# Optimization experiments

Measured on AMD Instinct MI355X. Metric: run time of the kernel, lower is better.

The kernel has to match this reference:

```python
import math
import jax, jax.numpy as jnp
from jax import lax

D_MODEL = 1024
BATCH = 32
SEQ = 256
DEPTH = 4
DEC_BATCH = 8
DEC_SEQ = 2048

GRID_W = 64
N_EVEN = (DEPTH + 1) // 2
N_ODD = DEPTH // 2
N_DIR = 2
N_MOD = 6
D_FF = 4 * D_MODEL
EPS = 1e-6
POS_BASE = 10000.0
D_A = D_MODEL // 2
S5_GROUP = 16
G_A = D_A // S5_GROUP
P_A = 64
D_B = D_MODEL // 2
H_B = 4
DK_B = D_B // H_B
DV_B = D_B // H_B
CHUNK = 64
CONV_K = 4
CONV_LEFT = (CONV_K - 1) // 2
D_RNN = D_MODEL
LRU_BLOCKS = 4
LRU_BS = D_RNN // LRU_BLOCKS
LRU_C = 8.0
IN_EVEN = 2 * D_A + 4 * D_B + 2 * N_DIR * H_B
IN_ODD = 2 * D_RNN


def rms_norm(x, g):
    xf = x.astype(jnp.float32)
    y = xf * lax.rsqrt(jnp.mean(xf * xf, axis=-1, keepdims=True) + EPS)
    return y * g.astype(jnp.float32)


def modulate(h, shift, scale):
    return h * (1.0 + scale) + shift


def split_cols(x, sizes):
    out, start = [], 0
    for s in sizes:
        out.append(x[..., start:start + s])
        start += s
    return out


def l2norm(x):
    return x * lax.rsqrt(jnp.sum(x * x, axis=-1, keepdims=True) + EPS)


def grid_sincos(n_tokens):
    f32 = jnp.float32
    rows = n_tokens // GRID_W
    row = jnp.repeat(jnp.arange(rows, dtype=f32), GRID_W)
    col = jnp.tile(jnp.arange(GRID_W, dtype=f32), rows)
    n_freq = D_MODEL // 4
    omega = POS_BASE ** (-jnp.arange(n_freq, dtype=f32) / n_freq)
    ar = row[:, None] * omega
    ac = col[:, None] * omega
    return jnp.concatenate([jnp.sin(ar), jnp.cos(ar), jnp.sin(ac), jnp.cos(ac)], axis=-1)


def dwconv_centred(x, w, b):
    L = x.shape[1]
    xp = jnp.pad(x, ((0, 0), (CONV_LEFT, CONV_K - 1 - CONV_LEFT), (0, 0)))
    out = b.astype(jnp.float32)
    for j in range(CONV_K):
        out = out + xp[:, j:j + L] * w[j].astype(jnp.float32)
    return out


def _real_combine(l, r):
    a_l, b_l = l
    a_r, b_r = r
    return a_l * a_r, a_r * b_l + b_r


def linear_scan(a, b, h0, reverse):
    a_cum, h = lax.associative_scan(_real_combine, (a, b), axis=1, reverse=reverse)
    h = h + a_cum * h0[:, None]
    final = h[:, 0] if reverse else h[:, -1]
    return h, final


def _complex_combine(l, r):
    ar_l, ai_l, br_l, bi_l = l
    ar_r, ai_r, br_r, bi_r = r
    return (ar_l * ar_r - ai_l * ai_r,
            ar_l * ai_r + ai_l * ar_r,
            ar_r * br_l - ai_r * bi_l + br_r,
            ar_r * bi_l + ai_r * br_l + bi_r)


def complex_scan(a_re, a_im, b_re, b_im, h0_re, h0_im, reverse):
    A_re, A_im, h_re, h_im = lax.associative_scan(
        _complex_combine, (a_re, a_im, b_re, b_im), axis=1, reverse=reverse)
    h0r = h0_re[:, None]
    h0i = h0_im[:, None]
    h_re = h_re + A_re * h0r - A_im * h0i
    h_im = h_im + A_re * h0i + A_im * h0r
    if reverse:
        return h_re, h_im, h_re[:, 0], h_im[:, 0]
    return h_re, h_im, h_re[:, -1], h_im[:, -1]


def s5_mixer(u, z, lam_re, lam_im, log_dt, b_re, b_im, c_re, c_im, d_skip, h0_re, h0_im):
    f32 = jnp.float32
    bsz, L, _ = u.shape
    uf = u.astype(f32)
    ug = uf.reshape(bsz, L, G_A, S5_GROUP)
    bu_re = jnp.einsum('blgc,gpc->blgp', ug, b_re.astype(f32))
    bu_im = jnp.einsum('blgc,gpc->blgp', ug, b_im.astype(f32))
    y = uf * d_skip.astype(f32)
    finals_re, finals_im = [], []
    for d in range(N_DIR):
        lr = lam_re[d].astype(f32)
        li = lam_im[d].astype(f32)
        dt = jnp.exp(log_dt[d].astype(f32))[:, None]
        mag = jnp.exp(lr * dt)
        ar = mag * jnp.cos(li * dt)
        ai = mag * jnp.sin(li * dt)
        den = lr * lr + li * li
        fr = ((ar - 1.0) * lr + ai * li) / den
        fi = (ai * lr - (ar - 1.0) * li) / den
        br = fr * bu_re - fi * bu_im
        bi = fr * bu_im + fi * bu_re
        shape = br.shape
        h_re, h_im, f_re, f_im = complex_scan(
            jnp.broadcast_to(ar, shape), jnp.broadcast_to(ai, shape), br, bi,
            h0_re[:, d].astype(f32), h0_im[:, d].astype(f32), reverse=(d == 1))
        y = y + (jnp.einsum('blgp,gcp->blgc', h_re, c_re.astype(f32))
                 - jnp.einsum('blgp,gcp->blgc', h_im, c_im.astype(f32))).reshape(bsz, L, D_A)
        finals_re.append(f_re)
        finals_im.append(f_im)
    out = jax.nn.gelu(y) * jax.nn.sigmoid(z.astype(f32))
    return out, jnp.stack(finals_re, axis=1), jnp.stack(finals_im, axis=1)


def gated_delta_chunked(q, k, v, beta, g, S0):
    bsz, L, H, _ = q.shape
    dv = v.shape[-1]
    n = L // CHUNK

    def to_chunks(t):
        return t.reshape(bsz, n, CHUNK, H, -1).transpose(1, 0, 3, 2, 4)

    qc, kc, vc = to_chunks(q), to_chunks(k), to_chunks(v)
    bc = beta.reshape(bsz, n, CHUNK, H).transpose(1, 0, 3, 2)
    gc = jnp.cumsum(g.reshape(bsz, n, CHUNK, H).transpose(1, 0, 3, 2), axis=-1)
    idx = jnp.arange(CHUNK)
    incl = idx[:, None] >= idx[None, :]
    strict = idx[:, None] > idx[None, :]
    decay = jnp.exp(jnp.where(incl, gc[..., :, None] - gc[..., None, :], -jnp.inf))
    kb = kc * bc[..., None]
    vb = vc * bc[..., None]
    lmat = jnp.where(strict, jnp.einsum('nbhcd,nbhed->nbhce', kb, kc) * decay, 0.0)
    a_mat = lmat + jnp.eye(CHUNK, dtype=lmat.dtype)
    rhs = jnp.concatenate([vb, kb * jnp.exp(gc)[..., None]], axis=-1)
    sol = lax.linalg.triangular_solve(a_mat, rhs, left_side=True, lower=True, unit_diagonal=True)
    u_c, w_c = sol[..., :dv], sol[..., dv:]
    qk = jnp.where(incl, jnp.einsum('nbhcd,nbhed->nbhce', qc, kc) * decay, 0.0)

    def step(S, xs):
        q_i, k_i, u_i, w_i, g_i, qk_i = xs
        v_new = u_i - jnp.einsum('bhck,bhkv->bhcv', w_i, S)
        o_i = (jnp.einsum('bhck,bhkv->bhcv', q_i * jnp.exp(g_i)[..., None], S)
               + jnp.einsum('bhce,bhev->bhcv', qk_i, v_new))
        g_last = g_i[..., -1:]
        S = (S * jnp.exp(g_last)[..., None]
             + jnp.einsum('bhck,bhcv->bhkv', k_i * jnp.exp(g_last - g_i)[..., None], v_new))
        return S, o_i

    S_fin, o = lax.scan(step, S0, (qc, kc, u_c, w_c, gc, qk))
    o = o.transpose(1, 0, 3, 2, 4).reshape(bsz, L, H, dv)
    return o, S_fin


def gdn_mixer(q, k, v, z, a_raw, b_raw, conv_w, conv_b, a_log, dt_bias, o_norm, S0):
    f32 = jnp.float32
    bsz, L, _ = q.shape
    qkv = jax.nn.silu(dwconv_centred(jnp.concatenate([q, k, v], axis=-1).astype(f32), conv_w, conv_b))
    qh, kh, vh = split_cols(qkv, (D_B, D_B, D_B))
    qh = l2norm(qh.reshape(bsz, L, H_B, DK_B)) * (DK_B ** -0.5)
    kh = l2norm(kh.reshape(bsz, L, H_B, DK_B))
    vh = vh.reshape(bsz, L, H_B, DV_B)
    a_raw = a_raw.astype(f32).reshape(bsz, L, N_DIR, H_B)
    b_raw = b_raw.astype(f32).reshape(bsz, L, N_DIR, H_B)
    o = 0.0
    finals = []
    for d in range(N_DIR):
        beta = jax.nn.sigmoid(b_raw[:, :, d])
        g = -jnp.exp(a_log[d].astype(f32)) * jax.nn.softplus(a_raw[:, :, d] + dt_bias[d].astype(f32))
        s0 = S0[:, d].astype(f32)
        if d == 0:
            o_d, s_d = gated_delta_chunked(qh, kh, vh, beta, g, s0)
        else:
            rev = lambda t: jnp.flip(t, axis=1)
            o_d, s_d = gated_delta_chunked(rev(qh), rev(kh), rev(vh), rev(beta), rev(g), s0)
            o_d = rev(o_d)
        o = o + o_d
        finals.append(s_d)
    o = rms_norm(o, o_norm) * jax.nn.silu(z.astype(f32).reshape(bsz, L, H_B, DV_B))
    return o.reshape(bsz, L, D_B), jnp.stack(finals, axis=1)


def rglru_mixer(xb, yb, conv_w, conv_b, w_r, b_r, w_i, b_i, lam, h0):
    f32 = jnp.float32
    bsz, L, _ = xb.shape
    x = dwconv_centred(xb.astype(f32), conv_w, conv_b)
    xblk = x.reshape(bsz, L, LRU_BLOCKS, LRU_BS)
    h_sum = 0.0
    finals = []
    for d in range(N_DIR):
        r = jax.nn.sigmoid(jnp.einsum('blni,nij->blnj', xblk, w_r[d].astype(f32)).reshape(bsz, L, D_RNN)
                           + b_r[d].astype(f32))
        i = jax.nn.sigmoid(jnp.einsum('blni,nij->blnj', xblk, w_i[d].astype(f32)).reshape(bsz, L, D_RNN)
                           + b_i[d].astype(f32))
        log_a = -LRU_C * r * jax.nn.softplus(-lam[d].astype(f32))
        a = jnp.exp(log_a)
        b = jnp.sqrt(-jnp.expm1(2.0 * log_a)) * (i * x)
        h, h_fin = linear_scan(a, b, h0[:, d].astype(f32), reverse=(d == 1))
        h_sum = h_sum + h
        finals.append(h_fin)
    return h_sum * jax.nn.gelu(yb.astype(f32)), jnp.stack(finals, axis=1)


def trunk(x, mod, s5_re0, s5_im0, delta0, lru0, p):
    dtype = x.dtype
    fin_re, fin_im, fin_delta, fin_lru = [], [], [], []
    for l in range(DEPTH):
        sh_m, sc_m, gt_m, sh_f, sc_f, gt_f = jnp.split(mod[l][:, None, :], N_MOD, axis=-1)
        h = modulate(rms_norm(x, p['norm_mix_pre'][l]), sh_m, sc_m)
        if l % 2 == 0:
            e = l // 2
            u_a, z_a, q, k, v, z_b, a_raw, b_raw = split_cols(
                h @ p['w_in_even'][e], (D_A, D_A, D_B, D_B, D_B, D_B, N_DIR * H_B, N_DIR * H_B))
            y_a, f_re, f_im = s5_mixer(u_a, z_a, p['s5_lam_re'][e], p['s5_lam_im'][e], p['s5_log_dt'][e],
                                       p['s5_b_re'][e], p['s5_b_im'][e], p['s5_c_re'][e], p['s5_c_im'][e],
# ... rest of the reference not shown
```

## Files before the change

### kernel.hip

```cpp
#include <hip/hip_runtime.h>
#include <hip/hip_cooperative_groups.h>
#include <cstdio>
#include <cstdint>
namespace cg = cooperative_groups;
__device__ __forceinline__ int bid_fresh() { int t = blockIdx.x; asm volatile("" : "+s"(t)); return t; }
__device__ __forceinline__ int grid_fresh() { int t = gridDim.x; asm volatile("" : "+s"(t)); return t; }
__device__ __forceinline__ int tid_fresh(int w) { asm volatile("" : "+s"(w)); int l; asm volatile("v_mbcnt_lo_u32_b32 %0, -1, 0\n\tv_mbcnt_hi_u32_b32 %0, -1, %0" : "=v"(l)); return w * 64 + l; }

namespace pg8 {
#define PG8_LAS __attribute__((address_space(3)))
typedef unsigned short bf16_t;
typedef short bf16x8 __attribute__((ext_vector_type(8)));
typedef float f32x4 __attribute__((ext_vector_type(4)));
typedef unsigned u32x4 __attribute__((ext_vector_type(4)));
typedef unsigned u32x2 __attribute__((ext_vector_type(2)));
constexpr int BM = 256, BK = 64, HALF = 128, HTB = HALF * BK * 2, STAGE_BYTES = 8 * HTB, NXCD = 8, WGM = 8;

__host__ __device__ __forceinline__ int lds_byte(int r, int c) { const int st = (r >> 4) * 2 + (c >> 5), rr = r & 15, cc = c & 31, ob = rr * 64 + cc * 2; return st * 1024 + (ob ^ (((ob >> 9) & 1) << 5)); }
__host__ __device__ __forceinline__ void stage_rc(int b, int& R, int& C) { const int st = b / 1024, sb = b % 1024, swz = sb ^ (((sb >> 9) & 1) << 5); R = (st >> 1) * 16 + swz / 64; C = (st & 1) * 32 + (swz % 64) / 2; }
__host__ __device__ __forceinline__ int perm32(int rho) { const int n = rho >> 4, i = rho & 15; return 8 * (i >> 2) + 4 * n + (i & 3); }

struct Unit { int pm, pn; };
struct Gemm { const bf16_t* A; const bf16_t* Bt; int M, N, K, lda, ablk, ashift, ldb, ksplit; };

// ... 189 lines not shown
        if (nloc == 0u) { xcd_barrier_complete(bar, x, nloc, nx); st[0] = nloc; st[1] = nx; }
        const unsigned old = xb_add(&bar[XB_XSUB(x)], 1u);
        const unsigned gen = old / nloc;
        if (old + 1u == (gen + 1u) * nloc) {
            __builtin_amdgcn_fence(__ATOMIC_RELEASE, "agent");
            asm volatile("s_waitcnt vmcnt(0)" ::: "memory");
            const unsigned og = xb_add(&bar[XB_TOP], 1u);
            const unsigned tg = og / nx;
            if (og + 1u == (tg + 1u) * nx) xb_add(&bar[XB_TOPGEN], 1u);
            else XB_SPIN(xb_ld(&bar[XB_TOPGEN]) == tg, bar);
            __builtin_amdgcn_fence(__ATOMIC_ACQUIRE, "agent");
            xb_add(&bar[XB_XGEN(x)], 1u);
            asm volatile("s_waitcnt vmcnt(0)" ::: "memory");
        } else {
            XB_SPIN(xb_ld(&bar[XB_XGEN(x)]) == gen, bar);
            __builtin_amdgcn_fence(__ATOMIC_ACQUIRE, "agent");
            asm volatile("s_waitcnt vmcnt(0)" ::: "memory");
        }
    }
    __syncthreads();
}
__device__ __forceinline__ void transpose_item(const float* W, int ldw, int nvalid, int K, bf16* WT, int dst_row0, LAS float* scr, int k0, int n0, int lane) {
    const int nn = n0 + (lane & 31); const bool ok = nn < nvalid;
#pragma unroll 8
    for (int i = 0; i < 32; ++i) { const int kk = 2 * i + (lane >> 5); scr[kk * 33 + (lane & 31)] = ok ? W[(size_t)(k0 + kk) * ldw + nn] : 0.f; }
    WAVE_SYNC();
    const int c = lane & 7;
#pragma unroll
    for (int j = 0; j < 4; ++j) { const int n = (lane >> 3) + 8 * j; const LAS float* s = scr + (8 * c) * 33 + n;
        u32x4 o; o.x = pk2(s[0 * 33], s[1 * 33]); o.y = pk2(s[2 * 33], s[3 * 33]); o.z = pk2(s[4 * 33], s[5 * 33]); o.w = pk2(s[6 * 33], s[7 * 33]);
        *(u32x4*)(WT + (size_t)(dst_row0 + n) * K + k0 + 8 * c) = o; }
    WAVE_SYNC();
}
__device__ __forceinline__ void phase_prologue(int wid0, const Params& P, LAS unsigned char* lds) {
    const int tid = tid_fresh(wid0), lane = tid & 63, wave = tid >> 6;
    LAS float* scr = (LAS float*)(lds + wave * 16384);
    const int gw = bid_fresh() * NWAVES + wave, NGW = grid_fresh() * NWAVES;
    unsigned char* ws = P.ws;
    constexpr int NA = 8192, NB = 8192, NC = 2 * 16 * 97, ND = 1024, NE = 2048, NF = 1024, NG = 1024, NTR = NA + NB + NC + ND + NE + NF + NG, NMOD = 4 * 24 * 16;
    for (int it = gw; it < NTR + NMOD; it += NGW) {
        int r = it;
        if (r < NA) { const int l = r >> 11, q = r & 2047; transpose_item(P.in[I_WMLPIN] + (size_t)l * 1024 * 4096, 4096, 4096, 1024, (bf16*)(ws + WS_W1T) + (size_t)l * 4096 * 1024, 32 * (q & 127), scr, 64 * (q >> 7), 32 * (q & 127), lane); continue; } r -= NA;
        if (r < NB) { const int l = r >> 11, q = r & 2047; transpose_item(P.in[I_WMLPOUT] + (size_t)l * 4096 * 1024, 1024, 1024, 4096, (bf16*)(ws + WS_W2T) + (size_t)l * 1024 * 4096, 32 * (q & 31), scr, 64 * (q >> 5), 32 * (q & 31), lane); continue; } r -= NB;
        if (r < NC) { const int e = r / 1552, q = r % 1552, kb = q / 97, nb = q % 97; transpose_item(P.in[I_WINE] + (size_t)e * 1024 * IN_EVEN_LD, IN_EVEN_LD, IN_EVEN_LD, 1024, (bf16*)(ws + WS_WINE) + (size_t)e * NB_E * 1024, 32 * nb, scr, 64 * kb, 32 * nb, lane); continue; } r -= NC;
        if (r < ND) { const int e = r >> 9, q = r & 511; transpose_item(P.in[I_WOUTE] + (size_t)e * 1024 * 1024, 1024, 1024, 1024, (bf16*)(ws + WS_WOUTE) + (size_t)e * 1024 * 1024, 32 * (q & 31), scr, 64 * (q >> 5), 32 * (q & 31), lane); continue; } r -= ND;
        if (r < NE) { const int o = r >> 10, q = r & 1023; transpose_item(P.in[I_WINO] + (size_t)o * 1024 * 2048, 2048, 2048, 1024, (bf16*)(ws + WS_WINO) + (size_t)o * 2048 * 1024, 32 * (q & 63), scr, 64 * (q >> 6), 32 * (q & 63), lane); continue; } r -= NE;
        if (r < NF) { const int o = r >> 9, q = r & 511; transpose_item(P.in[I_WOUTO] + (size_t)o * 1024 * 1024, 1024, 1024, 1024, (bf16*)(ws + WS_WOUTO) + (size_t)o * 1024 * 1024, 32 * (q & 31), scr, 64 * (q >> 5), 32 * (q & 31), lane); continue; } r -= NF;
        if (r < NG) { const int mat = r >> 5, q = r & 31, kb = q >> 3, nb = q & 7; const int blk = mat & 3, gate = (mat >> 2) & 1, od = mat >> 3;
            const float* src = (gate ? P.in[I_LWI] : P.in[I_LWR]) + (size_t)(od * 4 + blk) * 65536;
            const int j0 = nb * 32; const int drow = (blk * 2 + (j0 >> 7)) * 256 + gate * 128 + (j0 & 127);
            transpose_item(src, 256, 256, 256, (bf16*)(ws + WS_WG) + (size_t)od * 2048 * 256, drow - j0 + j0, scr, 64 * kb, j0, lane);
            continue; } r -= NG;
        {
            const int l = r / 384, rem = r % 384, ec = rem >> 4, ks = rem & 15, k0 = ks * 64;
#pragma unroll
            for (int rr = 0; rr < 9; ++rr) { const float cv = rr == 0 ? P.in[I_CCTX][k0 + lane] : P.in[I_C][(rr - 1) * 1024 + k0 + lane]; scr[rr * 64 + lane] = siluf_(cv); }
            WAVE_SYNC();
            f32x4 acc[9];
#pragma unroll
            for (int rr = 0; rr < 9; ++rr) acc[rr] = (f32x4){0.f, 0.f, 0.f, 0.f};
            const float* wp = P.in[I_WADA] + ((size_t)l * 1024 + k0) * 6144 + ec * 256 + lane * 4;
#pragma unroll 4
            for (int kk = 0; kk < 64; ++kk) { const f32x4 w4 = *(const f32x4*)(wp + (size_t)kk * 6144);
#pragma unroll
                for (int rr = 0; rr < 9; ++rr) acc[rr] += w4 * scr[rr * 64 + kk]; }
            float* part = (float*)(ws + WS_BIG) + ((size_t)(ks * 4 + l) * 9) * 6144 + ec * 256 + lane * 4;
#pragma unroll
            for (int rr = 0; rr < 9; ++rr) *(f32x4*)(part + (size_t)rr * 6144) = acc[rr];
            WAVE_SYNC();
        }
    }
    { u32x4* z = (u32x4*)0; (void)z;
      const size_t per = (size_t)(NB_E - 3104) * 1024 * 2 / 16;
      for (size_t i = (size_t)bid_fresh() * NTHR + tid; i < 2 * per; i += (size_t)grid_fresh() * NTHR) { const size_t e = i / per, q = i % per;
          *(u32x4*)(ws + WS_WINE + (e * NB_E + 3104) * 1024 * 2 + q * 16) = (u32x4){0u, 0u, 0u, 0u}; } }
}

__device__ __forceinline__ void phase_modreduce(int wid0, const Params& P) {
    const int tid = tid_fresh(wid0);
    const float* part = (const float*)(P.ws + WS_BIG); float* mod = (float*)(P.ws + WS_MOD);
    for (int i = bid_fresh() * NTHR + tid; i < 4 * 9 * 6144 / 4; i += grid_fresh() * NTHR) {
        const int l = i / (9 * 1536), e4 = i % 1536;
        f32x4 a = *(const f32x4*)(P.in[I_BADA] + (size_t)l * 6144 + e4 * 4);
#pragma unroll
        for (int ks = 0; ks < 16; ++ks) a += *(const f32x4*)(part + (size_t)ks * 4 * 9 * 6144 + (size_t)i * 4);
        *(f32x4*)(mod + (size_t)i * 4) = a; }
}
__device__ __forceinline__ void phase_rownorm(int wid0, const Params& P, int first, const bf16* obuf, const float* modg, int goff, const float* gpost, int has_next, const float* gpre, const float* mods, int soff, bf16* H) {
    const int tid = tid_fresh(wid0), lane = tid & 63, wave = tid >> 6;
    const int gw = bid_fresh() * NWAVES + wave, NGW = grid_fresh() * NWAVES;
    float* X = P.out;
    for (int m = gw; m < MT; m += NGW) {
        const int modrow = m < MCTX ? 0 : 1 + ((m - MCTX) >> 11);
        const float* mr = modg + (size_t)modrow * 6144; const float* ms = mods + (size_t)modrow * 6144;
        f32x4 x[4];
        if (first) {
            if (m < MCTX) {
#pragma unroll
                for (int j = 0; j < 4; ++j) x[j] = *(const f32x4*)(P.in[I_XP] + (size_t)m * DM + lane * 4 + 256 * j);
            } else {
                const int t = (m - MCTX) & 2047; const float prow = (float)(t >> 6), pcol = (float)(t & 63);
                f32x4 om;
#pragma unroll
                for (int e = 0; e < 4; ++e) om[e] = exp2f(-(float)(lane * 4 + e) * (13.287712379549449f / 256.0f));
#pragma unroll
                for (int j = 0; j < 4; ++j) { x[j] = *(const f32x4*)(P.in[I_XS] + (size_t)(m - MCTX) * DM + lane * 4 + 256 * j);
#pragma unroll
                    for (int e = 0; e < 4; ++e) { const float a = (j < 2 ? prow : pcol) * om[e]; x[j][e] += (j & 1) ? cosf(a) : sinf(a); } }
            }
        } else {
// ... 98 lines not shown
struct S5Dir { float ar, ai; bf16x8 Bf[8]; };
__device__ __forceinline__ void s5_dir_setup(const Params& P, int e, int d, int g, int lane, float& ar, float& ai, bf16x8 (&Bf)[8], bool needB) {
    const int quad = lane >> 4, l15 = lane & 15;
    const float dt = __expf(P.in[I_LOGDT][(e * 2 + d) * 32 + g]);
    const float lr = P.in[I_LAMRE][((e * 2 + d) * 32 + g) * 64 + lane], li = P.in[I_LAMIM][((e * 2 + d) * 32 + g) * 64 + lane];
    const float mag = expf(lr * dt); ar = mag * cosf(li * dt); ai = mag * sinf(li * dt);
    const float den = lr * lr + li * li;
    const float fr = ((ar - 1.0f) * lr + ai * li) / den, fi = (ai * lr - (ar - 1.0f) * li) / den;
    if (needB) {
#pragma unroll
        for (int nt = 0; nt < 8; ++nt) { const int col = 16 * nt + l15, p = col & 63;
            const float frp = shfl_i(fr, p), fip = shfl_i(fi, p);
            bf16x8 v = (bf16x8){0, 0, 0, 0, 0, 0, 0, 0};
            if (quad < 2) { const float* bre = P.in[I_BRE] + ((size_t)(e * 32 + g) * 64 + p) * 16 + quad * 8; const float* bim = P.in[I_BIM] + ((size_t)(e * 32 + g) * 64 + p) * 16 + quad * 8;
#pragma unroll
                for (int j = 0; j < 8; ++j) { const float br = bre[j], bi = bim[j]; const float val = (nt < 4) ? (frp * br - fip * bi) : (frp * bi + fip * br); v[j] = (short)f2bf(val); } }
            Bf[nt] = v; }
    }
}
__device__ __forceinline__ void s5_c_setup(const Params& P, int e, int g, int lane, bf16x8 (&Cf)[4]) {
    const int quad = lane >> 4, l15 = lane & 15;
#pragma unroll
    for (int ks = 0; ks < 4; ++ks) { const int col0 = 32 * ks + quad * 8; const bool im = col0 >= 64;
        const float* src = (im ? P.in[I_CIM] : P.in[I_CRE]) + ((size_t)(e * 32 + g) * 16 + l15) * 64 + (col0 & 63);
        bf16x8 v;
#pragma unroll
        for (int j = 0; j < 8; ++j) v[j] = (short)f2bf(im ? -src[j] : src[j]);
        Cf[ks] = v; }
}
__device__ __forceinline__ void s5_scan_seg(const Params& P, LAS unsigned char* wl, int lane, int d, int g, int m0, float ar, float ai, const bf16x8 (&Bf)[8], const bf16x8 (&Cf)[4],
                                            float& hr, float& hi, int mode, int ymode, const bf16* proj, float* ybuf, bf16* mixout, float dsk) {
    const int quad = lane >> 4, l15 = lane & 15;
    LAS float* BU = (LAS float*)wl; LAS bf16* HS = (LAS bf16*)(wl + 8448);
    for (int bi_ = 0; bi_ < 16; ++bi_) {
        const int blk = d ? 15 - bi_ : bi_;
        const int mb = m0 + 16 * blk;
        if (mode == 0) {
            bf16x8 a = (bf16x8){0, 0, 0, 0, 0, 0, 0, 0};
            if (quad < 2) { const int tt = d ? 15 - l15 : l15; a = *(const bf16x8*)(proj + (size_t)(mb + tt) * NPROJ_E + g * 16 + quad * 8); }
#pragma unroll
            for (int nt = 0; nt < 8; ++nt) { f32x4 acc = mfma16(a, Bf[nt], (f32x4){0.f, 0.f, 0.f, 0.f});
#pragma unroll
                for (int jj = 0; jj < 4; ++jj) BU[(quad * 4 + jj) * BU_P + 16 * nt + l15] = acc[jj]; }
            WAVE_SYNC();
        }
#pragma unroll
        for (int r = 0; r < 16; ++r) {
            float br = 0.f, bim = 0.f;
            if (mode == 0) { br = BU[r * BU_P + lane]; bim = BU[r * BU_P + 64 + lane]; }
            const float nr = ar * hr - ai * hi + br, ni = ar * hi + ai * hr + bim; hr = nr; hi = ni;
            HS[r * HS_P + lane] = (bf16)f2bf(hr); HS[r * HS_P + 64 + lane] = (bf16)f2bf(hi);
        }
        WAVE_SYNC();
        f32x4 y = (f32x4){0.f, 0.f, 0.f, 0.f};
#pragma unroll
        for (int ks = 0; ks < 4; ++ks) { const bf16x8 a = *(const LAS bf16x8*)(HS + l15 * HS_P + 32 * ks + quad * 8); y = mfma16(a, Cf[ks], y); }
        const int ch = g * 16 + l15;
#pragma unroll
        for (int jj = 0; jj < 4; ++jj) { const int row = quad * 4 + jj; const int tt = d ? 15 - row : row; const size_t m = (size_t)(mb + tt);
            float v = y[jj];
            if (ymode == 0) { v += dsk * bf2f(proj[m * NPROJ_E + ch]); ybuf[m * 512 + ch] = v; }
            else { v += ybuf[m * 512 + ch];
                if (ymode == 1) ybuf[m * 512 + ch] = v;
                else { const float z = bf2f(proj[m * NPROJ_E + 512 + ch]); mixout[m * DM + ch] = (bf16)f2bf(geluf_(v) * sigmoidf_(z)); } }
        }
        WAVE_SYNC();
    }
}
__device__ __forceinline__ void s5_task_main(const Params& P, LAS unsigned char* wl, int lane, int e, int sub, int g) {
    const bf16* proj = (const bf16*)(P.ws + WS_BIG); float* ybuf = (float*)(P.ws + WS_YBUF); bf16* mixout = (bf16*)(P.ws + WS_MIX);
    const bool lat = sub >= 32; const int q = sub - 32, b = lat ? (q >> 3) : sub, seg = lat ? (q & 7) : 0;
    const int m0 = lat ? MCTX + b * LLAT + seg * 256 : sub * 256;
    bf16x8 Cf[4]; s5_c_setup(P, e, g, lane, Cf);
    const float dsk = P.in[I_S5D][e * 512 + g * 16 + (lane & 15)];
#pragma unroll 1
    for (int d = 0; d < 2; ++d) {
        float ar, ai; bf16x8 Bf[8]; s5_dir_setup(P, e, d, g, lane, ar, ai, Bf, true);
        float hr = 0.f, hi = 0.f;
        if (lat && ((d == 0 && seg == 0) || (d == 1 && seg == 7))) { const size_t si = ((((size_t)b * 2 + e) * 2 + d) * 32 + g) * 64 + lane; hr = P.in[I_S5RE][si]; hi = P.in[I_S5IM][si]; }
        const int ymode = d == 0 ? 0 : (lat ? 1 : 2);
        s5_scan_seg(P, wl, lane, d, g, m0, ar, ai, Bf, Cf, hr, hi, 0, ymode, proj, ybuf, mixout, dsk);
        if (!lat) { const size_t si = ((((size_t)b * 2 + e) * 2 + d) * 32 + g) * 64 + lane; P.out[OUT_S5RE + si] = hr; P.out[OUT_S5IM + si] = hi; }
        else { float* F = (float*)(P.ws + WS_S5F) + ((((size_t)d * 64 + q) * 32 + g) * 64 + lane) * 2; F[0] = hr; F[1] = hi; }
    }
}
__device__ __forceinline__ void s5_task_corr(const Params& P, LAS unsigned char* wl, int lane, int e, int q, int g) {
    const bf16* proj = (const bf16*)(P.ws + WS_BIG); float* ybuf = (float*)(P.ws + WS_YBUF); bf16* mixout = (bf16*)(P.ws + WS_MIX);
    const int b = q >> 3, seg = q & 7, m0 = MCTX + b * LLAT + seg * 256;
    bf16x8 Cf[4]; s5_c_setup(P, e, g, lane, Cf);
    bf16x8 Bf[8];
#pragma unroll
    for (int i = 0; i < 8; ++i) Bf[i] = (bf16x8){0, 0, 0, 0, 0, 0, 0, 0};
    const float* Fb = (const float*)(P.ws + WS_S5F);
#pragma unroll 1
    for (int d = 0; d < 2; ++d) {
        float ar, ai; s5_dir_setup(P, e, d, g, lane, ar, ai, Bf, false);
        float pr = ar, pi = ai;
// ... 204 lines not shown
            for (int ks = 0; ks < 4; ++ks) { const bf16x8 a = ld_split8(Qs + (16 * mt + l15) * P128 + 32 * ks + quad * 4); acc = mfma16(a, Bst[ks], acc); }
#pragma unroll
            for (int jj = 0; jj < 4; ++jj) { const int i = 16 * mt + quad * 4 + jj; acc[jj] *= rq[i] * egs[i]; }
#pragma unroll
            for (int k2 = 0; k2 < 2; ++k2) { const bf16x8 a = ld_split8(QKs + (16 * mt + l15) * P64 + 32 * k2 + quad * 4); acc = mfma16(a, Bvn[k2], acc); }
#pragma unroll
            for (int jj = 0; jj < 4; ++jj) { const int i = 16 * mt + quad * 4 + jj; const int t = c0 + (dir ? 63 - i : i);
                Odir[(size_t)(m0 + t) * 512 + hd * 128 + 16 * w + l15] = (bf16)f2bf(acc[jj]); } }
        const float egl = rq[384];
#pragma unroll
        for (int mt = 0; mt < 8; ++mt) { f32x4 acc = Sacc[mt] * egl;
#pragma unroll
            for (int k2 = 0; k2 < 2; ++k2) { const bf16x8 a = ld_split8(KT + (16 * mt + l15) * P64 + 32 * k2 + quad * 4); acc = mfma16(a, Bvn[k2], acc); }
            Sacc[mt] = acc; }
#endif
        WAVE_SYNC();
    }
    if (!lat) { const int tid2 = tid_fresh(wid0), lane2 = tid2 & 63; float* dp = P.out + OUT_DELTA + sbase + (size_t)((lane2 >> 4) * 4) * 128 + 16 * w + (lane2 & 15);
#pragma unroll
        for (int mt = 0; mt < 8; ++mt)
#pragma unroll
            for (int jj = 0; jj < 4; ++jj) dp[(16 * mt + jj) * 128] = Sacc[mt][jj];
    }
    __syncthreads();
}

__device__ __forceinline__ void phase_mix_even(int wid0, const Params& P, LAS unsigned char* lds, int e, int mode = 3) {
    const int bid = bid_fresh(), G = grid_fresh();
    if (G == 256) {
        if (bid < 64) { const int s = 32 + (bid >> 3), hd = (bid >> 1) & 3, dir = bid & 1; if (mode & 1) gdn_chain(wid0, P, lds, e, s, hd, dir); }
        else { const int bb = bid - 64;
            if (mode & 1) for (int c = bb; c < 256; c += 192) { const int s = c >> 3, hd = (c >> 1) & 3, dir = c & 1; gdn_chain(wid0, P, lds, e, s, hd, dir); }
            if (mode & 2) { const int tid = tid_fresh(wid0), lane = tid & 63, wave = tid >> 6;
                for (int t = bb; t < 384; t += 192) { const int wt = t * 8 + wave; s5_task_main(P, lds + wave * S5_WLDS, lane, e, wt >> 5, wt & 31); } } }
    } else {
        for (int c = bid; c < 320; c += G) { const int s = c < 64 ? 32 + (c >> 3) : ((c - 64) >> 3), hd = (c >> 1) & 3, dir = c & 1; gdn_chain(wid0, P, lds, e, s, hd, dir); }
        const int tid = tid_fresh(wid0), lane = tid & 63, wave = tid >> 6;
        for (int t = bid; t < 384; t += G) { const int wt = t * 8 + wave; s5_task_main(P, lds + wave * S5_WLDS, lane, e, wt >> 5, wt & 31); }
    }
}
__device__ __forceinline__ void phase_fin_even(int wid0, const Params& P, LAS unsigned char* lds, int e) {
    const int tid = tid_fresh(wid0), lane = tid & 63, wave = tid >> 6;
    const int gw = bid_fresh() * NWAVES + wave, NGW = grid_fresh() * NWAVES;
    for (int wt = gw; wt < 2048; wt += NGW) s5_task_corr(P, lds + wave * S5_WLDS, lane, e, wt >> 5, wt & 31);
    const bf16* proj = (const bf16*)(P.ws + WS_BIG); const bf16* Of = (const bf16*)(P.ws + WS_H); const bf16* Ob = Of + (size_t)MT * 512; bf16* mixout = (bf16*)(P.ws + WS_MIX);
    for (int m = gw; m < MT; m += NGW) {
        const u32x4 a = *(const u32x4*)(Of + (size_t)m * 512 + lane * 8), bq = *(const u32x4*)(Ob + (size_t)m * 512 + lane * 8), z = *(const u32x4*)(proj + (size_t)m * NPROJ_E + 2560 + lane * 8);
        float o[8]; float ss = 0.f;
#pragma unroll
        for (int j = 0; j < 4; ++j) { o[2 * j] = bflo(a[j]) + bflo(bq[j]); o[2 * j + 1] = bfhi(a[j]) + bfhi(bq[j]); ss += o[2 * j] * o[2 * j] + o[2 * j + 1] * o[2 * j + 1]; }
        ss += shfl_i(ss, lane ^ 1); ss += shfl_i(ss, lane ^ 2); ss += shfl_i(ss, lane ^ 4); ss += shfl_i(ss, lane ^ 8);
        const float rs = rsqrtf(ss * (1.0f / 128.0f) + EPSF);
        const float* gn = P.in[I_GONORM] + e * 128 + (lane & 15) * 8;
        unsigned pw[4];
#pragma unroll
        for (int j = 0; j < 4; ++j) { const float z0 = bflo(z[j]), z1 = bfhi(z[j]); pw[j] = pk2(o[2 * j] * rs * gn[2 * j] * siluf_(z0), o[2 * j + 1] * rs * gn[2 * j + 1] * siluf_(z1)); }
        *(u32x4*)(mixout + (size_t)m * DM + 512 + lane * 8) = (u32x4){pw[0], pw[1], pw[2], pw[3]};
    }
}

__device__ __forceinline__ void phase_conv_odd(int wid0, const Params& P, int o) {
    const int tid = tid_fresh(wid0), lane = tid & 63, wave = tid >> 6;
    const int gw = bid_fresh() * NWAVES + wave, NGW = grid_fresh() * NWAVES;
    const bf16* proj = (const bf16*)(P.ws + WS_BIG); bf16* cx = (bf16*)(P.ws + WS_H);
    const float* cw = P.in[I_LCONVW] + (size_t)o * 4 * 1024; const float* cb = P.in[I_LCONVB] + o * 1024;
    for (int m = gw; m < MT; m += NGW) {
        const int t = m < MCTX ? (m & 255) : ((m - MCTX) & 2047); const int L = m < MCTX ? LCTX : LLAT;
#pragma unroll
        for (int h2 = 0; h2 < 2; ++h2) { const int ch = lane * 8 + 512 * h2;
            float acc[8];
#pragma unroll
            for (int j = 0; j < 8; ++j) acc[j] = cb[ch + j];
#pragma unroll
            for (int k = 0; k < 4; ++k) { const int tt = t - 1 + k; if (tt >= 0 && tt < L) { const u32x4 v = *(const u32x4*)(proj + (size_t)(m - 1 + k) * 2048 + ch);
#pragma unroll
                    for (int j = 0; j < 4; ++j) { acc[2 * j] += cw[k * 1024 + ch + 2 * j] * bflo(v[j]); acc[2 * j + 1] += cw[k * 1024 + ch + 2 * j + 1] * bfhi(v[j]); } } }
            *(u32x4*)(cx + (size_t)m * DM + ch) = (u32x4){pk2(acc[0], acc[1]), pk2(acc[2], acc[3]), pk2(acc[4], acc[5]), pk2(acc[6], acc[7])}; }
    }
}
__device__ __forceinline__ void phase_lru_scan(int wid0, const Params& P, int o, int d) {
    const int tid = tid_fresh(wid0), lane = tid & 63, wave = tid >> 6;
    const int gw = bid_fresh() * NWAVES + wave, NGW = grid_fresh() * NWAVES;
    const unsigned* G = (const unsigned*)(P.ws + WS_GATES); const bf16* proj = (const bf16*)(P.ws + WS_BIG); bf16* mixout = (bf16*)(P.ws + WS_MIX);
    for (int task = gw; task < 640; task += NGW) {
        int s, cg_;
        if (task < 128) { s = 32 + (task >> 4); cg_ = task & 15; } else { s = (task - 128) >> 4; cg_ = (task - 128) & 15; }
        const bool lat = s >= 32; const int b = lat ? s - 32 : s; const int L = lat ? LLAT : LCTX; const int m0 = lat ? MCTX + b * LLAT : s * LCTX;
        const int ch = cg_ * 64 + lane;
        float h = lat ? P.in[I_SLRU][(((size_t)b * 2 + o) * 2 + d) * 1024 + ch] : 0.f;
        if (d == 0) {
            unsigned ga[32], gb[32];
#define LRU_LD0(dst, tt) _Pragma("unroll") for (int i = 0; i < 32; ++i) dst[i] = G[(size_t)(m0 + (tt) + i) * DM + ch]
#define LRU_CP0(src, tt) _Pragma("unroll") for (int i = 0; i < 32; ++i) { h = __builtin_amdgcn_exp2f(bflo(src[i])) * h + bfhi(src[i]); mixout[(size_t)(m0 + (tt) + i) * DM + ch] = (bf16)f2bf(h); }
            LRU_LD0(ga, 0);
            for (int t0 = 0; t0 < L; t0 += 64) {
                LRU_LD0(gb, t0 + 32);
                LRU_CP0(ga, t0);
                if (t0 + 64 < L) { LRU_LD0(ga, t0 + 64); }
                LRU_CP0(gb, t0 + 32);
            }
        } else {
            unsigned ga[16], gb[16]; bf16 pa[16], pb[16], ya[16], yb[16];
#define LRU_LD1(g_, p_, y_, tt) _Pragma("unroll") for (int i = 0; i < 16; ++i) { const size_t m = (size_t)(m0 + L - 1 - ((tt) + i)); g_[i] = G[m * DM + ch]; p_[i] = mixout[m * DM + ch]; y_[i] = proj[m * 2048 + 1024 + ch]; }
#define LRU_CP1(g_, p_, y_, tt) _Pragma("unroll") for (int i = 0; i < 16; ++i) { const size_t m = (size_t)(m0 + L - 1 - ((tt) + i)); \
                h = __builtin_amdgcn_exp2f(bflo(g_[i])) * h + bfhi(g_[i]); mixout[m * DM + ch] = (bf16)f2bf((bf2f(p_[i]) + h) * geluf_(bf2f(y_[i]))); }
            LRU_LD1(ga, pa, ya, 0);
            for (int t0 = 0; t0 < L; t0 += 32) {
                LRU_LD1(gb, pb, yb, t0 + 16);
                LRU_CP1(ga, pa, ya, t0);
                if (t0 + 32 < L) { LRU_LD1(ga, pa, ya, t0 + 32); }
                LRU_CP1(gb, pb, yb, t0 + 16);
            }
        }
        if (!lat) P.out[OUT_LRU + (((size_t)b * 2 + o) * 2 + d) * 1024 + ch] = h;
    }
}
// ... 44 lines not shown
            if ((l & 1) == 0) { g = pg8::Gemm{H, (const bf16*)(ws + WS_WINE) + (size_t)eo * NB_E * 1024, MT, NB_E, 1024, 1024, 0, 0, 1024, 0}; E = EpiBf16<0>{BIG, NPROJ_E, (float*)(ws + WS_AB), (bf16*)(ws + WS_HALO)}; }
            else { g = pg8::Gemm{H, (const bf16*)(ws + WS_WINO) + (size_t)eo * 2048 * 1024, MT, 2048, 1024, 1024, 0, 0, 1024, 0}; E = EpiBf16<0>{BIG, 2048, nullptr, nullptr}; }
            S.init(g.M, g.N, G, bid);
            pg8::gemm_phase(wid0, lds, g, S, E); DUPG(pg8::gemm_phase(wid0, lds, g, S, E);)
        }
        GSYNC();
        if ((l & 1) == 0) {
            { FRESH(); phase_conv_even(wid0, P, eo); }
            GSYNC();
#ifdef PROBE_DUP_MIX
#pragma unroll 1
            for (int rep = 0; rep < 2; ++rep) { { FRESH(); phase_mix_even(wid0, P, lds, eo, rep == 0 ? 3 : PROBE_DUP_MIX); } GSYNC(); }
#else
            { FRESH(); phase_mix_even(wid0, P, lds, eo); }
            GSYNC();
#endif
            { FRESH(); phase_fin_even(wid0, P, lds, eo); }
            GSYNC();
        } else {
            { FRESH(); phase_conv_odd(wid0, P, eo); }
            GSYNC();
#ifdef PROBE_DUP_CONV
            { FRESH(); phase_conv_odd(wid0, P, eo); }
            GSYNC();
#endif
#pragma unroll 1
            for (int d = 0; d < 2; ++d) {
                { FRESH();
                pg8::Gemm g{H, (const bf16*)(ws + WS_WG) + (size_t)(eo * 2 + d) * 2048 * 256, MT, 2048, 256, 1024, 1, 1, 256, 0};
                EpiGates E{(unsigned*)(ws + WS_GATES), H, P.in[I_LBR] + (eo * 2 + d) * 1024, P.in[I_LBI] + (eo * 2 + d) * 1024, P.in[I_LLAM] + (eo * 2 + d) * 1024};
                pg8::StaticOrder S; S.init(g.M, g.N, G, bid);
                pg8::gemm_phase(wid0, lds, g, S, E); DUPG(pg8::gemm_phase(wid0, lds, g, S, E);) }
                GSYNC();
                { FRESH(); phase_lru_scan(wid0, P, eo, d); }
#ifdef PROBE_DUP_LRU0
                if (d == 0) { GSYNC(); FRESH(); phase_lru_scan(wid0, P, eo, d); }
#endif
                GSYNC();
            }
        }
        {
            FRESH();
            pg8::Gemm g{MIX, (const bf16*)(ws + ((l & 1) ? WS_WOUTO : WS_WOUTE)) + (size_t)eo * 1024 * 1024, MT, 1024, 1024, 1024, 0, 0, 1024, 0};
            EpiBf16<0> E{BIG, 1024, nullptr, nullptr}; pg8::StaticOrder S; S.init(g.M, g.N, G, bid);
            pg8::gemm_phase(wid0, lds, g, S, E); DUPG(pg8::gemm_phase(wid0, lds, g, S, E);)
        }
        GSYNC();
        { FRESH(); const float* modl = mod + (size_t)l * 9 * 6144;
        phase_rownorm(wid0, P, 0, BIG, modl, 2 * 1024, P.in[I_NMIXPOST] + l * 1024, 1, P.in[I_NMLPPRE] + l * 1024, modl, 3 * 1024, H); }
        GSYNC();
        {
            FRESH();
            pg8::Gemm g{H, (const bf16*)(ws + WS_W1T) + (size_t)l * 4096 * 1024, MT, 4096, 1024, 1024, 0, 0, 1024, 0};
            EpiBf16<1> E{BIG, 4096, nullptr, nullptr}; pg8::StaticOrder S; S.init(g.M, g.N, G, bid);
            pg8::gemm_phase(wid0, lds, g, S, E); DUPG(pg8::gemm_phase(wid0, lds, g, S, E);)
        }
        GSYNC();
        {
            FRESH();
            pg8::Gemm g{BIG, (const bf16*)(ws + WS_W2T) + (size_t)l * 1024 * 4096, MT, 1024, 4096, 4096, 0, 0, 4096, 0};
            EpiBf16<0> E{MIX, 1024, nullptr, nullptr}; pg8::StaticOrder S; S.init(g.M, g.N, G, bid);
            pg8::gemm_phase(wid0, lds, g, S, E); DUPG(pg8::gemm_phase(wid0, lds, g, S, E);)
        }
        GSYNC();
    }
    { FRESH();
    phase_rownorm(wid0, P, 0, MIX, mod + (size_t)3 * 9 * 6144, 5 * 1024, P.in[I_NMLPPOST] + 3 * 1024, 0, P.in[I_NMIXPRE], mod, 0, H); }
}

// ... 21 lines not shown
```

Before: 5.317 ms.

## Defer per-layer weight transposes into idle scan phases and prefetch S5 inputs

The prologue now transposes only layer 0's weights. Each later layer's weight transposes run on otherwise idle waves during the scan phases: odd-layer weights after the S5/DeltaNet work, and layer 2's weights in idle waves during the first LRU scan. The S5 scan loop also prefetches the next block's input fragment and loads the skip and gate operands before the MFMA chain, to hide global-memory latency. This shortens the serial prologue by overlapping weight preparation with latency-bound recurrent phases. The risk is contention in those phases, and correctness depends on the transposes finishing before the grid syncs that precede their use.

```diff
diff --git a/kernel.hip b/kernel.hip
--- a/kernel.hip
+++ b/kernel.hip
@@ -245,25 +245,32 @@
         *(u32x4*)(WT + (size_t)(dst_row0 + n) * K + k0 + 8 * c) = o; }
     WAVE_SYNC();
 }
+constexpr int WITEMS_EVEN = 4096 + 1552 + 512, WITEMS_ODD = 4096 + 1024 + 512 + 512;
+__device__ __forceinline__ void weight_item(const Params& P, LAS float* scr, int l, int r, int lane) {
+    unsigned char* ws = P.ws; const int eo = l >> 1;
+    if (r < 2048) { const int q = r; transpose_item(P.in[I_WMLPIN] + (size_t)l * 1024 * 4096, 4096, 4096, 1024, (bf16*)(ws + WS_W1T) + (size_t)l * 4096 * 1024, 32 * (q & 127), scr, 64 * (q >> 7), 32 * (q & 127), lane); return; } r -= 2048;
+    if (r < 2048) { const int q = r; transpose_item(P.in[I_WMLPOUT] + (size_t)l * 4096 * 1024, 1024, 1024, 4096, (bf16*)(ws + WS_W2T) + (size_t)l * 1024 * 4096, 32 * (q & 31), scr, 64 * (q >> 5), 32 * (q & 31), lane); return; } r -= 2048;
+    if ((l & 1) == 0) {
+        if (r < 1552) { const int kb = r / 97, nb = r % 97; transpose_item(P.in[I_WINE] + (size_t)eo * 1024 * IN_EVEN_LD, IN_EVEN_LD, IN_EVEN_LD, 1024, (bf16*)(ws + WS_WINE) + (size_t)eo * NB_E * 1024, 32 * nb, scr, 64 * kb, 32 * nb, lane); return; } r -= 1552;
+        { const int q = r; transpose_item(P.in[I_WOUTE] + (size_t)eo * 1024 * 1024, 1024, 1024, 1024, (bf16*)(ws + WS_WOUTE) + (size_t)eo * 1024 * 1024, 32 * (q & 31), scr, 64 * (q >> 5), 32 * (q & 31), lane); return; }
+    } else {
+        if (r < 1024) { const int q = r; transpose_item(P.in[I_WINO] + (size_t)eo * 1024 * 2048, 2048, 2048, 1024, (bf16*)(ws + WS_WINO) + (size_t)eo * 2048 * 1024, 32 * (q & 63), scr, 64 * (q >> 6), 32 * (q & 63), lane); return; } r -= 1024;
+        if (r < 512) { const int q = r; transpose_item(P.in[I_WOUTO] + (size_t)eo * 1024 * 1024, 1024, 1024, 1024, (bf16*)(ws + WS_WOUTO) + (size_t)eo * 1024 * 1024, 32 * (q & 31), scr, 64 * (q >> 5), 32 * (q & 31), lane); return; } r -= 512;
+        { const int mat = eo * 16 + (r >> 5), q = r & 31, kb = q >> 3, nb = q & 7; const int blk = mat & 3, gate = (mat >> 2) & 1, od = mat >> 3;
+          const float* src = (gate ? P.in[I_LWI] : P.in[I_LWR]) + (size_t)(od * 4 + blk) * 65536;
+          const int j0 = nb * 32; const int drow = (blk * 2 + (j0 >> 7)) * 256 + gate * 128 + (j0 & 127);
+          transpose_item(src, 256, 256, 256, (bf16*)(ws + WS_WG) + (size_t)od * 2048 * 256, drow, scr, 64 * kb, j0, lane); return; }
+    }
+}
 __device__ __forceinline__ void phase_prologue(int wid0, const Params& P, LAS unsigned char* lds) {
     const int tid = tid_fresh(wid0), lane = tid & 63, wave = tid >> 6;
     LAS float* scr = (LAS float*)(lds + wave * 16384);
     const int gw = bid_fresh() * NWAVES + wave, NGW = grid_fresh() * NWAVES;
     unsigned char* ws = P.ws;
-    constexpr int NA = 8192, NB = 8192, NC = 2 * 16 * 97, ND = 1024, NE = 2048, NF = 1024, NG = 1024, NTR = NA + NB + NC + ND + NE + NF + NG, NMOD = 4 * 24 * 16;
+    constexpr int NTR = WITEMS_EVEN, NMOD = 4 * 24 * 16;
     for (int it = gw; it < NTR + NMOD; it += NGW) {
         int r = it;
-        if (r < NA) { const int l = r >> 11, q = r & 2047; transpose_item(P.in[I_WMLPIN] + (size_t)l * 1024 * 4096, 4096, 4096, 1024, (bf16*)(ws + WS_W1T) + (size_t)l * 4096 * 1024, 32 * (q & 127), scr, 64 * (q >> 7), 32 * (q & 127), lane); continue; } r -= NA;
-        if (r < NB) { const int l = r >> 11, q = r & 2047; transpose_item(P.in[I_WMLPOUT] + (size_t)l * 4096 * 1024, 1024, 1024, 4096, (bf16*)(ws + WS_W2T) + (size_t)l * 1024 * 4096, 32 * (q & 31), scr, 64 * (q >> 5), 32 * (q & 31), lane); continue; } r -= NB;
-        if (r < NC) { const int e = r / 1552, q = r % 1552, kb = q / 97, nb = q % 97; transpose_item(P.in[I_WINE] + (size_t)e * 1024 * IN_EVEN_LD, IN_EVEN_LD, IN_EVEN_LD, 1024, (bf16*)(ws + WS_WINE) + (size_t)e * NB_E * 1024, 32 * nb, scr, 64 * kb, 32 * nb, lane); continue; } r -= NC;
-        if (r < ND) { const int e = r >> 9, q = r & 511; transpose_item(P.in[I_WOUTE] + (size_t)e * 1024 * 1024, 1024, 1024, 1024, (bf16*)(ws + WS_WOUTE) + (size_t)e * 1024 * 1024, 32 * (q & 31), scr, 64 * (q >> 5), 32 * (q & 31), lane); continue; } r -= ND;
-        if (r < NE) { const int o = r >> 10, q = r & 1023; transpose_item(P.in[I_WINO] + (size_t)o * 1024 * 2048, 2048, 2048, 1024, (bf16*)(ws + WS_WINO) + (size_t)o * 2048 * 1024, 32 * (q & 63), scr, 64 * (q >> 6), 32 * (q & 63), lane); continue; } r -= NE;
-        if (r < NF) { const int o = r >> 9, q = r & 511; transpose_item(P.in[I_WOUTO] + (size_t)o * 1024 * 1024, 1024, 1024, 1024, (bf16*)(ws + WS_WOUTO) + (size_t)o * 1024 * 1024, 32 * (q & 31), scr, 64 * (q >> 5), 32 * (q & 31), lane); continue; } r -= NF;
-        if (r < NG) { const int mat = r >> 5, q = r & 31, kb = q >> 3, nb = q & 7; const int blk = mat & 3, gate = (mat >> 2) & 1, od = mat >> 3;
-            const float* src = (gate ? P.in[I_LWI] : P.in[I_LWR]) + (size_t)(od * 4 + blk) * 65536;
-            const int j0 = nb * 32; const int drow = (blk * 2 + (j0 >> 7)) * 256 + gate * 128 + (j0 & 127);
-            transpose_item(src, 256, 256, 256, (bf16*)(ws + WS_WG) + (size_t)od * 2048 * 256, drow - j0 + j0, scr, 64 * kb, j0, lane);
-            continue; } r -= NG;
+        if (r < NTR) { weight_item(P, scr, 0, r, lane); continue; } r -= NTR;
         {
             const int l = r / 384, rem = r % 384, ec = rem >> 4, ks = rem & 15, k0 = ks * 64;
 #pragma unroll
@@ -283,12 +290,10 @@
             WAVE_SYNC();
         }
     }
-    { u32x4* z = (u32x4*)0; (void)z;
-      const size_t per = (size_t)(NB_E - 3104) * 1024 * 2 / 16;
+    { const size_t per = (size_t)(NB_E - 3104) * 1024 * 2 / 16;
       for (size_t i = (size_t)bid_fresh() * NTHR + tid; i < 2 * per; i += (size_t)grid_fresh() * NTHR) { const size_t e = i / per, q = i % per;
           *(u32x4*)(ws + WS_WINE + (e * NB_E + 3104) * 1024 * 2 + q * 16) = (u32x4){0u, 0u, 0u, 0u}; } }
 }
-
 __device__ __forceinline__ void phase_modreduce(int wid0, const Params& P) {
     const int tid = tid_fresh(wid0);
     const float* part = (const float*)(P.ws + WS_BIG); float* mod = (float*)(P.ws + WS_MOD);
@@ -453,12 +458,20 @@
                                             float& hr, float& hi, int mode, int ymode, const bf16* proj, float* ybuf, bf16* mixout, float dsk) {
     const int quad = lane >> 4, l15 = lane & 15;
     LAS float* BU = (LAS float*)wl; LAS bf16* HS = (LAS bf16*)(wl + 8448);
+    const int ch = g * 16 + l15;
+    bf16x8 a_next = (bf16x8){0, 0, 0, 0, 0, 0, 0, 0};
+    if (mode == 0 && quad < 2) { const int blk0 = d ? 15 : 0; const int tt = d ? 15 - l15 : l15; a_next = *(const bf16x8*)(proj + (size_t)(m0 + 16 * blk0 + tt) * NPROJ_E + g * 16 + quad * 8); }
     for (int bi_ = 0; bi_ < 16; ++bi_) {
         const int blk = d ? 15 - bi_ : bi_;
         const int mb = m0 + 16 * blk;
+        const bf16x8 a = a_next;
+        if (mode == 0 && quad < 2 && bi_ + 1 < 16) { const int blkn = d ? 14 - bi_ : bi_ + 1; const int tt = d ? 15 - l15 : l15; a_next = *(const bf16x8*)(proj + (size_t)(m0 + 16 * blkn + tt) * NPROJ_E + g * 16 + quad * 8); }
+        float pre[4], zz[4];
+#pragma unroll
+        for (int jj = 0; jj < 4; ++jj) { const int row = quad * 4 + jj; const int tt = d ? 15 - row : row; const size_t m = (size_t)(mb + tt);
+            pre[jj] = (ymode == 0) ? dsk * bf2f(proj[m * NPROJ_E + ch]) : ybuf[m * 512 + ch];
+            zz[jj] = (ymode == 2) ? bf2f(proj[m * NPROJ_E + 512 + ch]) : 0.f; }
         if (mode == 0) {
-            bf16x8 a = (bf16x8){0, 0, 0, 0, 0, 0, 0, 0};
-            if (quad < 2) { const int tt = d ? 15 - l15 : l15; a = *(const bf16x8*)(proj + (size_t)(mb + tt) * NPROJ_E + g * 16 + quad * 8); }
 #pragma unroll
             for (int nt = 0; nt < 8; ++nt) { f32x4 acc = mfma16(a, Bf[nt], (f32x4){0.f, 0.f, 0.f, 0.f});
 #pragma unroll
@@ -475,15 +488,12 @@
         WAVE_SYNC();
         f32x4 y = (f32x4){0.f, 0.f, 0.f, 0.f};
 #pragma unroll
-        for (int ks = 0; ks < 4; ++ks) { const bf16x8 a = *(const LAS bf16x8*)(HS + l15 * HS_P + 32 * ks + quad * 8); y = mfma16(a, Cf[ks], y); }
-        const int ch = g * 16 + l15;
+        for (int ks = 0; ks < 4; ++ks) { const bf16x8 af = *(const LAS bf16x8*)(HS + l15 * HS_P + 32 * ks + quad * 8); y = mfma16(af, Cf[ks], y); }
 #pragma unroll
         for (int jj = 0; jj < 4; ++jj) { const int row = quad * 4 + jj; const int tt = d ? 15 - row : row; const size_t m = (size_t)(mb + tt);
-            float v = y[jj];
-            if (ymode == 0) { v += dsk * bf2f(proj[m * NPROJ_E + ch]); ybuf[m * 512 + ch] = v; }
-            else { v += ybuf[m * 512 + ch];
-                if (ymode == 1) ybuf[m * 512 + ch] = v;
-                else { const float z = bf2f(proj[m * NPROJ_E + 512 + ch]); mixout[m * DM + ch] = (bf16)f2bf(geluf_(v) * sigmoidf_(z)); } }
+            const float v = y[jj] + pre[jj];
+            if (ymode != 2) ybuf[m * 512 + ch] = v;
+            else mixout[m * DM + ch] = (bf16)f2bf(geluf_(v) * sigmoidf_(zz[jj]));
         }
         WAVE_SYNC();
     }
@@ -754,11 +764,15 @@
         else { const int bb = bid - 64;
             if (mode & 1) for (int c = bb; c < 256; c += 192) { const int s = c >> 3, hd = (c >> 1) & 3, dir = c & 1; gdn_chain(wid0, P, lds, e, s, hd, dir); }
             if (mode & 2) { const int tid = tid_fresh(wid0), lane = tid & 63, wave = tid >> 6;
-                for (int t = bb; t < 384; t += 192) { const int wt = t * 8 + wave; s5_task_main(P, lds + wave * S5_WLDS, lane, e, wt >> 5, wt & 31); } } }
+                for (int t = bb; t < 384; t += 192) { const int wt = t * 8 + wave; s5_task_main(P, lds + wave * S5_WLDS, lane, e, wt >> 5, wt & 31); } }
+            if (mode == 3) { __syncthreads(); const int tid = tid_fresh(wid0), lane = tid & 63, wave = tid >> 6;
+                for (int it = bb * NWAVES + wave; it < WITEMS_ODD; it += 192 * NWAVES) weight_item(P, (LAS float*)(lds + wave * 16384), 2 * e + 1, it, lane); } }
     } else {
         for (int c = bid; c < 320; c += G) { const int s = c < 64 ? 32 + (c >> 3) : ((c - 64) >> 3), hd = (c >> 1) & 3, dir = c & 1; gdn_chain(wid0, P, lds, e, s, hd, dir); }
         const int tid = tid_fresh(wid0), lane = tid & 63, wave = tid >> 6;
         for (int t = bid; t < 384; t += G) { const int wt = t * 8 + wave; s5_task_main(P, lds + wave * S5_WLDS, lane, e, wt >> 5, wt & 31); }
+        __syncthreads();
+        for (int it = bid * NWAVES + wave; it < WITEMS_ODD; it += G * NWAVES) weight_item(P, (LAS float*)(lds + wave * 16384), 2 * e + 1, it, lane);
     }
 }
 __device__ __forceinline__ void phase_fin_even(int wid0, const Params& P, LAS unsigned char* lds, int e) {
@@ -800,10 +814,12 @@
             *(u32x4*)(cx + (size_t)m * DM + ch) = (u32x4){pk2(acc[0], acc[1]), pk2(acc[2], acc[3]), pk2(acc[4], acc[5]), pk2(acc[6], acc[7])}; }
     }
 }
-__device__ __forceinline__ void phase_lru_scan(int wid0, const Params& P, int o, int d) {
+__device__ __forceinline__ void phase_lru_scan(int wid0, const Params& P, LAS unsigned char* lds, int o, int d) {
     const int tid = tid_fresh(wid0), lane = tid & 63, wave = tid >> 6;
     const int gw = bid_fresh() * NWAVES + wave, NGW = grid_fresh() * NWAVES;
     const unsigned* G = (const unsigned*)(P.ws + WS_GATES); const bf16* proj = (const bf16*)(P.ws + WS_BIG); bf16* mixout = (bf16*)(P.ws + WS_MIX);
+    if (d == 0 && o == 0 && NGW > 640) {
+        for (int it = gw - 640; it >= 0 && it < WITEMS_EVEN; it += NGW - 640) weight_item(P, (LAS float*)(lds + wave * 16384), 2, it, lane); }
     for (int task = gw; task < 640; task += NGW) {
         int s, cg_;
         if (task < 128) { s = 32 + (task >> 4); cg_ = task & 15; } else { s = (task - 128) >> 4; cg_ = (task - 128) & 15; }
@@ -914,9 +930,9 @@
                 pg8::StaticOrder S; S.init(g.M, g.N, G, bid);
                 pg8::gemm_phase(wid0, lds, g, S, E); DUPG(pg8::gemm_phase(wid0, lds, g, S, E);) }
                 GSYNC();
-                { FRESH(); phase_lru_scan(wid0, P, eo, d); }
+                { FRESH(); phase_lru_scan(wid0, P, lds, eo, d); }
 #ifdef PROBE_DUP_LRU0
-                if (d == 0) { GSYNC(); FRESH(); phase_lru_scan(wid0, P, eo, d); }
+                if (d == 0) { GSYNC(); FRESH(); phase_lru_scan(wid0, P, lds, eo, d); }
 #endif
                 GSYNC();
             }
```

New measurement: 5.254 ms. About the same (-1.2%).
